# Optimization experiments

Hardware: AMD Instinct MI355X
Metric: run time of the kernel (lower is better)

Reference implementation:

```python
"""Hybrid decoder trunk: DEPTH post-norm (DeepNorm) layers, each a single mixer sub-layer
with parallel head groups (Hymba-style).

Each layer reads x of shape (BATCH, SEQ, D_MODEL) through ONE combined input projection.
Its columns are partitioned into:
  * a DSA sparse-attention head group: MLA-style queries, a shared low-rank kv latent,
    lightning-indexer queries, keys and head weights, and a SiLU gate;
  * an S5 diagonal state-space channel group: SSM input channels and a SiLU gate.
The gated branch outputs are concatenated over head groups and passed through ONE output
projection. The result is then x <- LayerNorm(alpha * x + y).

Input:  x (BATCH, SEQ, D_MODEL) float32, plus per-layer parameters stacked on a leading DEPTH axis.
Output: (BATCH, SEQ, D_MODEL).
"""
import math
import jax, jax.numpy as jnp
from jax import lax

D_MODEL = 1024
BATCH = 16
SEQ = 4096
DEPTH = 4

D_MIX = D_MODEL
ATT_HEADS = 8
ATT_HEAD_DIM = 64
ATT_WIDTH = ATT_HEADS * ATT_HEAD_DIM
KV_LATENT = 128
IDX_HEADS = 8
IDX_DIM = 32
TOPK_MAX = 256
Q_BLOCK = 128
SSM_WIDTH = D_MIX - ATT_WIDTH
GROUP_CH = 16
N_GROUPS = SSM_WIDTH // GROUP_CH
STATE = 64
DT_MIN = 0.001
DT_MAX = 0.1
LN_EPS = 1e-5
RMS_EPS = 1e-6
DEEPNORM_ALPHA = (2 * DEPTH) ** 0.25
DEEPNORM_BETA = (8 * DEPTH) ** -0.25
SPLITS = (ATT_WIDTH, KV_LATENT, IDX_HEADS * IDX_DIM, IDX_DIM, IDX_HEADS, ATT_WIDTH, SSM_WIDTH, SSM_WIDTH)
D_IN = sum(SPLITS)


def _split_points():
    pts, acc = [], 0
    for s in SPLITS[:-1]:
        acc += s
        pts.append(acc)
    return pts


def layer_norm(x, g, b):
    xf = x.astype(jnp.float32)
    mu = jnp.mean(xf, axis=-1, keepdims=True)
    var = jnp.mean(jnp.square(xf - mu), axis=-1, keepdims=True)
    y = (xf - mu) * lax.rsqrt(var + LN_EPS) * g.astype(jnp.float32) + b.astype(jnp.float32)
    return y.astype(x.dtype)


def rms_norm(x, g):
    xf = x.astype(jnp.float32)
    y = xf * lax.rsqrt(jnp.mean(jnp.square(xf), axis=-1, keepdims=True) + RMS_EPS)
    return y * g.astype(jnp.float32)


def dsa_attention(q, c_kv, q_idx, k_idx, w_idx, kv_g, w_uk, w_uv):
    '''Causal DSA sparse attention.

    A lightning indexer scores every visible key: I[t,s] = sum_h w[t,h] relu(q_idx[t,h].k_idx[s]).
    Each query keeps its top-k admissible keys, gathers their shared latent, and runs
    MLA-style multi-head attention on the gathered latents (keys absorbed via w_uk,
    values via w_uv).
    Shapes: q (B,S,ATT_WIDTH), c_kv (B,S,KV_LATENT), q_idx (B,S,IDX_HEADS*IDX_DIM),
    k_idx (B,S,IDX_DIM), w_idx (B,S,IDX_HEADS). Returns (B,S,ATT_WIDTH).
    '''
    bsz, seq, _ = q.shape
    n_sel = min(TOPK_MAX, seq // 4)
    n_blk = seq // Q_BLOCK
    c = rms_norm(c_kv, kv_g)
    qh = q.reshape(bsz, seq, ATT_HEADS, ATT_HEAD_DIM)
    q_lat = jnp.einsum('bshd,hcd->bshc', qh, w_uk).astype(jnp.float32) * (ATT_HEAD_DIM ** -0.5)
    qi = q_idx.reshape(bsz, seq, IDX_HEADS, IDX_DIM).astype(jnp.float32) * (IDX_DIM ** -0.5)
    ki = k_idx.astype(jnp.float32)
    wi = w_idx.astype(jnp.float32) * (IDX_HEADS ** -0.5)
    key_pos = jnp.arange(seq, dtype=jnp.int32)
    neg = jnp.finfo(jnp.float32).min

    def to_blocks(a):
        return jnp.moveaxis(a.reshape(bsz, n_blk, Q_BLOCK, *a.shape[2:]), 1, 0)

    def block(args):
        blk, ql_b, qi_b, wi_b = args
        q_pos = blk * Q_BLOCK + jnp.arange(Q_BLOCK, dtype=jnp.int32)
        causal = key_pos[None, :] <= q_pos[:, None]
        idx_logits = jnp.einsum('bthd,bsd->bths', qi_b, ki)
        index_score = jnp.einsum('bths,bth->bts', jax.nn.relu(idx_logits), wi_b)
        index_score = jnp.where(causal[None], index_score, neg)
        _, sel = lax.top_k(index_score, n_sel)
        valid = sel <= q_pos[None, :, None]
        c_sel = jax.vmap(lambda cb, ib: cb[ib])(c, sel)
        s = jnp.einsum('bthc,btkc->bthk', ql_b, c_sel)
        s = jnp.where(valid[:, :, None, :], s, neg)
        p = jax.nn.softmax(s, axis=-1)
        return jnp.einsum('bthk,btkc->bthc', p, c_sel)

    o_lat = lax.map(block, (jnp.arange(n_blk, dtype=jnp.int32), to_blocks(q_lat), to_blocks(qi), to_blocks(wi)))
    o_lat = jnp.moveaxis(o_lat, 0, 1).reshape(bsz, seq, ATT_HEADS, KV_LATENT)
    out = jnp.einsum('bshc,hcd->bshd', o_lat.astype(w_uv.dtype), w_uv)
    return out.reshape(bsz, seq, ATT_WIDTH).astype(q.dtype)


def _ssm_combine(e_i, e_j):
    a_i, b_i = e_i
    a_j, b_j = e_j
    return a_j * a_i, a_j * b_i + b_j


def s5_branch(u, log_dt, a_re, a_im, b_re, b_im, c_re, c_im, d_skip, w_glu, b_glu):
    '''S5 layer with channel groups of GROUP_CH, each driving one STATE-dim complex diagonal state (MIMO).

    ZOH discretisation: A_bar = exp(L dt), B_bar = (A_bar - 1) / L * B.
    x_t = A_bar x_{t-1} + B_bar u_t, via an associative scan over positions.
    y_t = Re(C x_t) + D u_t, then GELU and a GLU. u: (B,S,SSM_WIDTH) -> (B,S,SSM_WIDTH).
    '''
    bsz, seq, _ = u.shape
    f32 = jnp.float32
    u32 = u.astype(f32).reshape(bsz, seq, N_GROUPS, GROUP_CH)
    lam = lax.complex(a_re.astype(f32), a_im.astype(f32))
    dt = jnp.exp(log_dt.astype(f32))[:, None]
    a_bar = jnp.exp(lam * dt)
    b_bar = ((a_bar - 1.0) / lam)[..., None] * lax.complex(b_re.astype(f32), b_im.astype(f32))
    c_mat = lax.complex(c_re.astype(f32), c_im.astype(f32))
    bu = jnp.einsum('bsgc,gpc->bsgp', u32.astype(jnp.complex64), b_bar)
    a_seq = jnp.broadcast_to(a_bar[None, None], (1, seq, N_GROUPS, STATE))
    _, states = lax.associative_scan(_ssm_combine, (a_seq, bu), axis=1)
    y = jnp.einsum('bsgp,gcp->bsgc', states, c_mat).real + d_skip.astype(f32) * u32
    y = jax.nn.gelu(y.reshape(bsz, seq, SSM_WIDTH))
    h = jnp.einsum('bsc,ce->bse', y, w_glu.astype(f32)) + b_glu.astype(f32)
    val, gate = jnp.split(h, 2, axis=-1)
    return (val * jax.nn.sigmoid(gate)).astype(u.dtype)


def hybrid_layer(x, w_in, kv_g, w_uk, w_uv, log_dt, a_re, a_im, b_re, b_im, c_re, c_im, d_skip, w_glu, b_glu, w_out, ln_g, ln_b):
    proj = jnp.einsum('bsd,de->bse', x, w_in)
    q, c_kv, q_idx, k_idx, w_idx, gate_a, u, gate_s = jnp.split(proj, _split_points(), axis=-1)
    att = dsa_attention(q, c_kv, q_idx, k_idx, w_idx, kv_g, w_uk, w_uv)
    ssm = s5_branch(u, log_dt, a_re, a_im, b_re, b_im, c_re, c_im, d_skip, w_glu, b_glu)
    mixed = jnp.concatenate([att * jax.nn.silu(gate_a), ssm * jax.nn.silu(gate_s)], axis=-1)
    y = jnp.einsum('bse,ed->bsd', mixed, w_out)
    return layer_norm(DEEPNORM_ALPHA * x + y, ln_g, ln_b)


def setup_inputs(seed: int = 0) -> dict:
    key = jax.random.key(seed)
    ks = jax.random.split(key, 19)
    f = jnp.float32
    L = DEPTH
    nrm = jax.random.normal
    x = nrm(ks[0], (BATCH, SEQ, D_MODEL), f)
    w_in = nrm(ks[1], (L, D_MODEL, D_IN), f) * (D_MODEL ** -0.5)
    kv_norm_g = 1.0 + 0.1 * nrm(ks[2], (L, KV_LATENT), f)
    w_uk = nrm(ks[3], (L, ATT_HEADS, KV_LATENT, ATT_HEAD_DIM), f) * (KV_LATENT ** -0.5)
    w_uv = nrm(ks[4], (L, ATT_HEADS, KV_LATENT, ATT_HEAD_DIM), f) * (KV_LATENT ** -0.5) * DEEPNORM_BETA
    log_dt = jax.random.uniform(ks[5], (L, N_GROUPS), f, minval=math.log(DT_MIN), maxval=math.log(DT_MAX))
    n = jnp.arange(STATE, dtype=f)
    a_re = -0.5 + 0.01 * nrm(ks[6], (L, N_GROUPS, STATE), f)
    a_im = jnp.pi * n + 0.01 * nrm(ks[7], (L, N_GROUPS, STATE), f)
    b_re = nrm(ks[8], (L, N_GROUPS, STATE, GROUP_CH), f) * ((2 * GROUP_CH) ** -0.5)
    b_im = nrm(ks[9], (L, N_GROUPS, STATE, GROUP_CH), f) * ((2 * GROUP_CH) ** -0.5)
    c_re = nrm(ks[10], (L, N_GROUPS, GROUP_CH, STATE), f) * ((2 * STATE) ** -0.5)
    c_im = nrm(ks[11], (L, N_GROUPS, GROUP_CH, STATE), f) * ((2 * STATE) ** -0.5)
    d_skip = nrm(ks[12], (L, N_GROUPS, GROUP_CH), f)
    w_glu = nrm(ks[13], (L, SSM_WIDTH, 2 * SSM_WIDTH), f) * (SSM_WIDTH ** -0.5)
    b_glu = 0.01 * nrm(ks[14], (L, 2 * SSM_WIDTH), f)
    w_out = nrm(ks[15], (L, D_MIX, D_MODEL), f) * (D_MIX ** -0.5) * DEEPNORM_BETA
    ln_g = 1.0 + 0.1 * nrm(ks[16], (L, D_MODEL), f)
    ln_b = 0.01 * nrm(ks[17], (L, D_MODEL), f)
    return {'x': x, 'w_in': w_in, 'kv_norm_g': kv_norm_g, 'w_uk': w_uk, 'w_uv': w_uv,
            'log_dt': log_dt, 'a_re': a_re, 'a_im': a_im, 'b_re': b_re, 'b_im': b_im,
            'c_re': c_re, 'c_im': c_im, 'd_skip': d_skip, 'w_glu': w_glu, 'b_glu': b_glu,
            'w_out': w_out, 'ln_g': ln_g, 'ln_b': ln_b}


def reference(x, w_in, kv_norm_g, w_uk, w_uv, log_dt, a_re, a_im, b_re, b_im, c_re, c_im, d_skip, w_glu, b_glu, w_out, ln_g, ln_b):
    h = x
    for l in range(DEPTH):
        h = hybrid_layer(h, w_in[l], kv_norm_g[l], w_uk[l], w_uv[l], log_dt[l], a_re[l], a_im[l],
                         b_re[l], b_im[l], c_re[l], c_im[l], d_skip[l], w_glu[l], b_glu[l],
                         w_out[l], ln_g[l], ln_b[l])
    return h
```

## Files before the change

### kernel.hip

```cpp
#include <hip/hip_runtime.h>
#include <hip/hip_bf16.h>
#include <hip/hip_cooperative_groups.h>
#include <cstdio>
namespace cg = cooperative_groups;

typedef __attribute__((ext_vector_type(8))) short bf16x8;
typedef __attribute__((ext_vector_type(4))) short s16x4;
typedef __attribute__((ext_vector_type(4))) float f32x4;
typedef __attribute__((ext_vector_type(16))) float f32x16;
typedef unsigned short u16;
typedef unsigned long long u64;

#define NTOK 65536
#define SEQL 4096
#define NBATCH 16
#define DM 1024
#define DIN 2472
#define NPAD 2560
#define DEPTH 4
#define NGRP 32
#define TCH 16
#define NCHUNK 4096
#define ALPHA 1.681792830507429f
#define SMEM_BYTES 151552
#define NTHR 512
#define NWV 8
#define REG_STRIDE 18944
#define KROW 272

#define MiB (1024ull * 1024ull)
#define OFF_XB    (0ull)
#define OFF_QB    (128 * MiB)
#define OFF_CKV   (192 * MiB)
#define OFF_CN    (224 * MiB)
#define OFF_QI    (240 * MiB)
#define OFF_KI    (272 * MiB)
#define OFF_WI    (276 * MiB)
#define OFF_SGA   (278 * MiB)
#define OFF_SGS   (342 * MiB)
#define OFF_UGM   (406 * MiB)
#define OFF_QL    (470 * MiB)
#define OFF_S     (598 * MiB)
#define OFF_STATS (662 * MiB)
#define OFF_WINT  (663 * MiB)
#define OFF_WOUTT (683 * MiB)
#define OFF_WGLUT (691 * MiB)
#define OFF_WUK   (695 * MiB)
#define OFF_WUVP  (696 * MiB)
#define OFF_OP1   (697 * MiB)
#define OFF_OP2   (705 * MiB)
#define OFF_AT    (729 * MiB)

struct Params {
  const float *x, *w_in, *kvg, *w_uk, *w_uv, *log_dt, *a_re, *a_im, *b_re, *b_im, *c_re, *c_im, *d_skip, *w_glu, *b_glu, *w_out, *ln_g, *ln_b;
  float* out;
  char* ws;
  int phase_lo, phase_hi;
};

struct Ctx { int tid, bid, G; };
#define OPAQUE_V(x) asm volatile("" : "+v"(x))
#define OPAQUE_S(x) asm volatile("" : "+s"(x))

__device__ __forceinline__ u16 f2bf(float f) {
  unsigned u = __float_as_uint(f);
  u += 0x7fffu + ((u >> 16) & 1u);
  return (u16)(u >> 16);
}
__device__ __forceinline__ float bf2f(u16 h) { return __uint_as_float(((unsigned)h) << 16); }
typedef __attribute__((ext_vector_type(2))) __bf16 bf16x2_t;
typedef __attribute__((ext_vector_type(2))) float f32x2_t;
__device__ __forceinline__ unsigned pack2(float a, float b) {
  f32x2_t v = {a, b};
  bf16x2_t r = __builtin_convertvector(v, bf16x2_t);
  return *(unsigned*)&r;
}
__device__ __forceinline__ float sigmoid_fast(float v) { return __builtin_amdgcn_rcpf(1.f + __builtin_amdgcn_exp2f(-1.4426950408889634f * v)); }
__device__ __forceinline__ float silu_f(float v) { return v * sigmoid_fast(v); }
__device__ __forceinline__ float gelu_tanh(float y) {
  float t = 0.7978845608028654f * (y + 0.044715f * y * y * y);
  return y * sigmoid_fast(2.f * t);
}

struct GemmDesc {
  const u16* A; const u16* A2; const u16* Bt;
  long a_bs, a2_bs, b_bs;
  int lda, lda2, ldb, ksplit;
  int M, N, K, nbatch;
};

#define LDT 72
#define CLD 260

__device__ __forceinline__ void run_epilogue(const Params& p, int l, int epi, int b, int row0, int col0, int tid, const float* sC, int ncols);

__device__ __forceinline__ void gemm_phase(const Ctx& cx, const GemmDesc& d, int epi, const Params& p, int l, char* smem) {
  const int tid = cx.tid, lane = tid & 63, wid = __builtin_amdgcn_readfirstlane(tid >> 6), wr = wid >> 2, wc = wid & 3;
  const int nM = d.M >> 8, nN = (d.N + 255) >> 8, nk = d.K >> 6;
  const int T = d.nbatch * nM * nN;
  const int G = cx.G, bid = cx.bid;
  int start, step, end;
  if ((G & 7) == 0) {
    int per = G >> 3, chunk = (T + 7) >> 3, xcd = bid & 7;
    start = xcd * chunk + (bid >> 3); step = per; end = min(T, (xcd + 1) * chunk);
  } else { start = bid; step = G; end = T; }
  const int lrow = lane >> 3;
  const int lsrc0 = ((lane & 7) ^ ((lane >> 4) & 7)) * 8;
  const int lsrc1 = ((lane & 7) ^ ((4 + (lane >> 4)) & 7)) * 8;
  const int fsw = (lane >> 1) & 7;
  const int ncols = min(256, d.N);
  const bool active = wc * 64 < ncols;
  for (int t = start; t < end; t += step) {
    const int n = t % nN; const int r = t / nN; const int m = r % nM; const int b = r / nM;
    const u16* Ab = d.A + (long)b * d.a_bs + (long)(m * 256) * d.lda;
    const u16* A2b = d.A2 ? d.A2 + (long)b * d.a2_bs + (long)(m * 256) * d.lda2 : nullptr;
    const u16* Bb = d.Bt + (long)b * d.b_bs + (long)(n * 256) * d.ldb;
    f32x4 acc[8][4];
#pragma unroll
    for (int i = 0; i < 8; ++i)
#pragma unroll
      for (int j = 0; j < 4; ++j) acc[i][j] = (f32x4){0.f, 0.f, 0.f, 0.f};
#define STAGE(kt_, s_) do { \
      const int k0_ = (kt_) * 64; \
      const u16* ap_; long ld_; \
      if (k0_ < d.ksplit) { ap_ = Ab + k0_; ld_ = d.lda; } else { ap_ = A2b + (k0_ - d.ksplit); ld_ = d.lda2; } \
      char* sa_ = smem + (s_) * 65536; \
      _Pragma("unroll") for (int j = 0; j < 4; ++j) { \
        const int g_ = wid * 4 + j;     \
        const int ls_ = (j & 1) ? lsrc1 : lsrc0; \
        __builtin_amdgcn_global_load_lds((const unsigned*)(ap_ + (long)(g_ * 8 + lrow) * ld_ + ls_), \
                                         (unsigned*)(sa_ + g_ * 1024 + lane * 16), 16, 0, 0); \
        const int br_ = (g_ * 8 + lrow) & (ncols - 1);     \
        __builtin_amdgcn_global_load_lds((const unsigned*)(Bb + (long)br_ * d.ldb + k0_ + ls_), \
                                         (unsigned*)(sa_ + 32768 + g_ * 1024 + lane * 16), 16, 0, 0); \
      } \
    } while (0)
    __syncthreads();
    STAGE(0, 0);
    asm volatile("s_waitcnt vmcnt(0)" ::: "memory");
    __builtin_amdgcn_s_barrier();
    const int arow = (wr * 128 + (lane & 15)) * 128, brow = 32768 + (wc * 64 + (lane & 15)) * 128;
    for (int kt = 0; kt < nk; ++kt) {
      const int s = kt & 1;
      if (kt + 1 < nk) STAGE(kt + 1, s ^ 1);
      if (active) {
        const char* sb = smem + s * 65536;
#pragma unroll 1
        for (int kh = 0; kh < 2; ++kh) {
          bf16x8 fa[8], fb[4];
          const int co = (((4 * kh + (lane >> 4)) ^ fsw) * 16);
#pragma unroll
          for (int nt = 0; nt < 4; ++nt) fb[nt] = *(const bf16x8*)(sb + brow + nt * 16 * 128 + co);
          fa[0] = *(const bf16x8*)(sb + arow + co);
          fa[1] = *(const bf16x8*)(sb + arow + 16 * 128 + co);
          __builtin_amdgcn_sched_barrier(0);
          acc[0][0] = __builtin_amdgcn_mfma_f32_16x16x32_bf16(fb[0], fa[0], acc[0][0], 0, 0, 0);
          __builtin_amdgcn_sched_barrier(0);
#pragma unroll
          for (int mt = 2; mt < 8; ++mt) fa[mt] = *(const bf16x8*)(sb + arow + mt * 16 * 128 + co);
          __builtin_amdgcn_sched_barrier(0);
#pragma unroll
          for (int nt = 1; nt < 4; ++nt)
            acc[0][nt] = __builtin_amdgcn_mfma_f32_16x16x32_bf16(fb[nt], fa[0], acc[0][nt], 0, 0, 0);
#pragma unroll
          for (int nt = 0; nt < 4; ++nt)
            acc[1][nt] = __builtin_amdgcn_mfma_f32_16x16x32_bf16(fb[nt], fa[1], acc[1][nt], 0, 0, 0);
          __builtin_amdgcn_sched_barrier(0);
#pragma unroll
          for (int mt = 2; mt < 8; ++mt)
#pragma unroll
            for (int nt = 0; nt < 4; ++nt)
              acc[mt][nt] = __builtin_amdgcn_mfma_f32_16x16x32_bf16(fb[nt], fa[mt], acc[mt][nt], 0, 0, 0);
          __builtin_amdgcn_sched_barrier(0);
        }
      }
      asm volatile("s_waitcnt vmcnt(0)" ::: "memory");
      __builtin_amdgcn_s_barrier();
    }
    float* sC = (float*)smem;
#pragma unroll
    for (int q = 0; q < 2; ++q) {
      if (q) __syncthreads();
      if (active) {
#pragma unroll
        for (int mt2 = 0; mt2 < 4; ++mt2)
#pragma unroll
          for (int nt = 0; nt < 4; ++nt)
            *(f32x4*)(sC + (wr * 64 + mt2 * 16 + (lane & 15)) * CLD + wc * 64 + nt * 16 + 4 * (lane >> 4)) = acc[4 * q + mt2][nt];
      }
      __syncthreads();
      run_epilogue(p, l, epi, b, m * 256 + q * 64, n * 256, tid, sC, ncols);
    }
  }
}

__device__ __forceinline__ uint2 pack4(float4 v) {
  uint2 pk;
  pk.x = pack2(v.x, v.y);
  pk.y = pack2(v.z, v.w);
  return pk;
}
__device__ __forceinline__ float4 unpack4(uint2 u) {
  float4 v;
  v.x = __uint_as_float(u.x << 16); v.y = __uint_as_float(u.x & 0xffff0000u);
  v.z = __uint_as_float(u.y << 16); v.w = __uint_as_float(u.y & 0xffff0000u);
  return v;
}
template <class F>
__device__ __forceinline__ void epi_each(int row0, int col0, int tid, const float* sC, int ncols, const F& f) {
#pragma unroll 2
  for (int j = 0; j < 16; ++j) {
    const int e = tid + NTHR * j;
    const int r = e >> 6, c = (e & 63) * 4;
    if (c < ncols) {
      const float4 v = *(const float4*)(sC + r * CLD + c);
      f(row0 + r + (r & 64), col0 + c, v);
    }
  }
}

struct EpiInProj {
  u16 *qb, *qi, *ki, *sga, *sgs, *ugm, *cn; float *wi; const float* kvg;
  __device__ __forceinline__ void run(int b, int row0, int col0, int tid, const float* sC, int ncols) const {
    const EpiInProj& s = *this;
    if (col0 == 512) {
      const int lane = tid & 63;
      const float4 gv = *(const float4*)(s.kvg + (lane & 31) * 4);
#pragma unroll 2
      for (int j = 0; j < 16; ++j) {
        const int e = tid + NTHR * j;
        const int r = e >> 6, c = (e & 63) * 4;
        const float4 v = *(const float4*)(sC + r * CLD + c);
        const long row = row0 + r + (r & 64);
        float ss = v.x * v.x + v.y * v.y + v.z * v.z + v.w * v.w;
        ss += __shfl_xor(ss, 16); ss += __shfl_xor(ss, 8); ss += __shfl_xor(ss, 4); ss += __shfl_xor(ss, 2); ss += __shfl_xor(ss, 1);
        if (c < 128) {
          const float rs = rsqrtf(ss * (1.f / 128.f) + 1e-6f);
          float4 w; w.x = v.x * rs * gv.x; w.y = v.y * rs * gv.y; w.z = v.z * rs * gv.z; w.w = v.w * rs * gv.w;
          *(uint2*)(s.cn + row * 128 + c) = pack4(w);
        } else {
          *(uint2*)(s.qi + row * 256 + (c - 128)) = pack4(v);
        }
      }
      return;
    }
    epi_each(row0, col0, tid, sC, ncols, [&](int row, int col, float4 v) {
      if (col < 512) *(uint2*)(s.qb + (long)row * 512 + col) = pack4(v);
      else if (col < 896) *(uint2*)(s.qi + (long)row * 256 + (col - 640)) = pack4(v);
      else if (col < 928) *(uint2*)(s.ki + (long)row * 32 + (col - 896)) = pack4(v);
      else if (col < 936) { float4 w = v; w.x *= 0.0625f; w.y *= 0.0625f; w.z *= 0.0625f; w.w *= 0.0625f; *(float4*)(s.wi + (long)row * 8 + (col - 928)) = w; }
      else if (col < 1024) {}
      else if (col < 1536) { float4 w; w.x = silu_f(v.x); w.y = silu_f(v.y); w.z = silu_f(v.z); w.w = silu_f(v.w); *(uint2*)(s.sga + (long)row * 512 + (col - 1024)) = pack4(w); }
      else if (col < 2048) { int cc = col - 1536; *(uint2*)(s.ugm + ((long)(cc >> 4) * NTOK + row) * 16 + (cc & 15)) = pack4(v); }
      else { float4 w; w.x = silu_f(v.x); w.y = silu_f(v.y); w.z = silu_f(v.z); w.w = silu_f(v.w); *(uint2*)(s.sgs + (long)row * 512 + (col - 2048)) = pack4(w); }
    });
  }
};
struct EpiQlat {
  u16* ql;
  __device__ __forceinline__ void run(int b, int row0, int col0, int tid, const float* sC, int ncols) const {
    u16* o = ql;
    epi_each(row0, col0, tid, sC, ncols, [&](int row, int col, float4 v) { *(uint2*)(o + (long)row * 1024 + b * 128 + col) = pack4(v); });
  }
};
struct EpiS {
  float* S;
  __device__ __forceinline__ void run(int b, int row0, int col0, int tid, const float* sC, int ncols) const {
    float* o = S;
    epi_each(row0, col0, tid, sC, ncols, [&](int row, int col, float4 v) { *(float4*)(o + ((long)b * NCHUNK + row) * 128 + col) = v; });
  }
};
struct EpiUv {
  const u16* sga; u16* mixed;
  __device__ __forceinline__ void run(int b, int row0, int col0, int tid, const float* sC, int ncols) const {
    const u16* g = sga; u16* o = mixed;
    epi_each(row0, col0, tid, sC, ncols, [&](int row, int col, float4 v) {
      int c2 = b * 128 + col;
      float4 gv = unpack4(*(const uint2*)(g + (long)row * 512 + c2));
      float4 w; w.x = v.x * gv.x; w.y = v.y * gv.y; w.z = v.z * gv.z; w.w = v.w * gv.w;
      *(uint2*)(o + (long)row * 1024 + c2) = pack4(w);
    });
  }
};
struct EpiY {
  const u16* ugm; const float* dsk; u16* yact;
  __device__ __forceinline__ void run(int b, int row0, int col0, int tid, const float* sC, int ncols) const {
    const u16* u = ugm; const float* dd = dsk; u16* o = yact;
    epi_each(row0, col0, tid, sC, ncols, [&](int row, int col, float4 v) {
      int t = col >> 4, c = col & 15;
      long token = (long)row * TCH + t;
      float4 uv = unpack4(*(const uint2*)(u + ((long)b * NTOK + token) * 16 + c));
      float4 dv = *(const float4*)(dd + b * 16 + c);
      float4 w;
      w.x = gelu_tanh(v.x + dv.x * uv.x); w.y = gelu_tanh(v.y + dv.y * uv.y);
      w.z = gelu_tanh(v.z + dv.z * uv.z); w.w = gelu_tanh(v.w + dv.w * uv.w);
      *(uint2*)(o + token * 512 + b * 16 + c) = pack4(w);
    });
  }
};
struct EpiGlu {
  const u16* sgs; const float* bglu; u16* mixed;
  __device__ __forceinline__ void run(int b, int row0, int col0, int tid, const float* sC, int ncols) const {
#pragma unroll 2
    for (int jj = 0; jj < 8; ++jj) {
      const int e = tid + NTHR * jj;
      const int r = e >> 5, q = e & 31, gi = q >> 3, qq = q & 7;
      const float4 va = *(const float4*)(sC + r * CLD + gi * 64 + qq * 4);
      const float4 ga = *(const float4*)(sC + r * CLD + gi * 64 + 32 + qq * 4);
      const int j = (col0 >> 1) + gi * 32 + qq * 4;
      const long row = row0 + r + (r & 64);
      const float4 bv = *(const float4*)(bglu + j), bg = *(const float4*)(bglu + 512 + j);
      const float4 sg = unpack4(*(const uint2*)(sgs + row * 512 + j));
      float4 w;
      w.x = (va.x + bv.x) * sigmoid_fast(ga.x + bg.x) * sg.x;
      w.y = (va.y + bv.y) * sigmoid_fast(ga.y + bg.y) * sg.y;
      w.z = (va.z + bv.z) * sigmoid_fast(ga.z + bg.z) * sg.z;
      w.w = (va.w + bv.w) * sigmoid_fast(ga.w + bg.w) * sg.w;
      *(uint2*)(mixed + row * 1024 + 512 + j) = pack4(w);
    }
  }
};
struct EpiOut {
  const float* xin; float* z; const float* stats; const float* g; const float* bb; int first;
  __device__ __forceinline__ void run(int b, int row0, int col0, int tid, const float* sC, int ncols) const {
    const EpiOut& s = *this;
    epi_each(row0, col0, tid, sC, ncols, [&](int row, int col, float4 v) {
      long idx = (long)row * 1024 + col;
      float4 xp;
      if (s.first) xp = *(const float4*)(s.xin + idx);
      else {
        float mu = s.stats[2 * row], rs = s.stats[2 * row + 1];
        float4 zo = *(const float4*)(s.z + idx), gv = *(const float4*)(s.g + col), bv = *(const float4*)(s.bb + col);
        xp.x = (zo.x - mu) * rs * gv.x + bv.x; xp.y = (zo.y - mu) * rs * gv.y + bv.y;
        xp.z = (zo.z - mu) * rs * gv.z + bv.z; xp.w = (zo.w - mu) * rs * gv.w + bv.w;
      }
      float4 o; o.x = ALPHA * xp.x + v.x; o.y = ALPHA * xp.y + v.y; o.z = ALPHA * xp.z + v.z; o.w = ALPHA * xp.w + v.w;
      *(float4*)(s.z + idx) = o;
    });
  }
};

template <class CM>
__device__ __forceinline__ void transpose_tile(const Ctx& cx, const float* src, int sld, u16* dst, int dld, int k0, int n0, const CM& colmap, char* smem) {
  float* tile = (float*)smem;
  const int tid = cx.tid;
  __syncthreads();
  for (int e = tid; e < 4096; e += NTHR) {
    int kk = e >> 6, nn = e & 63;
    int sc = colmap(n0 + nn);
    tile[kk * 65 + nn] = sc >= 0 ? src[(long)(k0 + kk) * sld + sc] : 0.f;
  }
  __syncthreads();
  for (int e = tid; e < 4096; e += NTHR) {
    int nn = e >> 6, kk = e & 63;
    dst[(long)(n0 + nn) * dld + k0 + kk] = f2bf(tile[kk * 65 + nn]);
  }
}

__device__ __forceinline__ void ssm_ops(const Ctx& cx, const Params& p, int l, int g, char* smem) {
  float* ap = (float*)smem;
  float* bbm = ap + 17 * 64 * 2;
  float* ccm = bbm + 64 * 16 * 2;
  float* kj = ccm + 16 * 64 * 2;
  const int tid = cx.tid;
  const int lg = l * NGRP + g;
  __syncthreads();
  if (tid < 64) {
    const int pp = tid;
    float dt = expf(p.log_dt[lg]);
    float lr = p.a_re[lg * 64 + pp], li = p.a_im[lg * 64 + pp];
    for (int j = 0; j <= 16; ++j) {
      float mag = expf(lr * dt * (float)j);
      float sn, cs; sincosf(li * dt * (float)j, &sn, &cs);
      ap[(j * 64 + pp) * 2] = mag * cs; ap[(j * 64 + pp) * 2 + 1] = mag * sn;
    }
    float ar = ap[(1 * 64 + pp) * 2], ai = ap[(1 * 64 + pp) * 2 + 1];
    float den = lr * lr + li * li;
    float cr = ((ar - 1.f) * lr + ai * li) / den;
    float ci = (ai * lr - (ar - 1.f) * li) / den;
    for (int c = 0; c < 16; ++c) {
      float br = p.b_re[((long)lg * 64 + pp) * 16 + c], bi = p.b_im[((long)lg * 64 + pp) * 16 + c];
      bbm[(pp * 16 + c) * 2] = cr * br - ci * bi;
      bbm[(pp * 16 + c) * 2 + 1] = cr * bi + ci * br;
    }
    float* at = (float*)(p.ws + OFF_AT) + ((long)lg * 64 + pp) * 2;
    at[0] = ap[(16 * 64 + pp) * 2]; at[1] = ap[(16 * 64 + pp) * 2 + 1];
  }
  for (int e = tid; e < 1024; e += NTHR) {
    ccm[e * 2] = p.c_re[(long)lg * 1024 + e];
    ccm[e * 2 + 1] = p.c_im[(long)lg * 1024 + e];
  }
  __syncthreads();
  for (int e = tid; e < 4096; e += NTHR) {
    int j = e >> 8, cp = (e >> 4) & 15, c = e & 15;
    float s = 0.f;
    for (int pp = 0; pp < 64; ++pp) {
      float c_r = ccm[(cp * 64 + pp) * 2], c_i = ccm[(cp * 64 + pp) * 2 + 1];
      float a_r = ap[(j * 64 + pp) * 2], a_i = ap[(j * 64 + pp) * 2 + 1];
      float er = c_r * a_r - c_i * a_i, ei = c_r * a_i + c_i * a_r;
      s += er * bbm[(pp * 16 + c) * 2] - ei * bbm[(pp * 16 + c) * 2 + 1];
    }
    kj[e] = s;
  }
  __syncthreads();
  u16* op2 = (u16*)(p.ws + OFF_OP2) + (long)lg * 256 * 384;
  for (int e = tid; e < 256 * 384; e += NTHR) {
    int n = e / 384, k = e - n * 384;
    int t = n >> 4, cp = n & 15;
    float v;
    if (k < 256) {
      int s = k >> 4, c = k & 15;
      v = (s <= t) ? kj[((t - s) * 16 + cp) * 16 + c] : 0.f;
    } else {
      int j = k - 256, pp = j & 63;
      float c_r = ccm[(cp * 64 + pp) * 2], c_i = ccm[(cp * 64 + pp) * 2 + 1];
      float a_r = ap[((t + 1) * 64 + pp) * 2], a_i = ap[((t + 1) * 64 + pp) * 2 + 1];
      v = (j < 64) ? (c_r * a_r - c_i * a_i) : -(c_r * a_i + c_i * a_r);
    }
    op2[e] = f2bf(v);
  }
  u16* op1 = (u16*)(p.ws + OFF_OP1) + (long)lg * 128 * 256;
  for (int e = tid; e < 128 * 256; e += NTHR) {
    int j = e >> 8, k = e & 255;
    int pp = j & 63, s = k >> 4, c = k & 15;
    float a_r = ap[((15 - s) * 64 + pp) * 2], a_i = ap[((15 - s) * 64 + pp) * 2 + 1];
    float b_r = bbm[(pp * 16 + c) * 2], b_i = bbm[(pp * 16 + c) * 2 + 1];
    float v = (j < 64) ? (a_r * b_r - a_i * b_i) : (a_r * b_i + a_i * b_r);
    op1[e] = f2bf(v);
  }
}

__device__ __forceinline__ void prologue_phase(const Ctx& cx, const Params& p, char* smem) {
  const int G = cx.G, bid = cx.bid, tid = cx.tid;
  for (int it = bid; it < DEPTH * NGRP; it += G) ssm_ops(cx, p, it / NGRP, it % NGRP, smem);
  for (int it = bid; it < DEPTH * 16 * 40; it += G) {
    int l = it / 640, r = it % 640, kt = r / 40, ntile = r % 40;
    transpose_tile(cx, p.w_in + (long)l * DM * DIN, DIN, (u16*)(p.ws + OFF_WINT) + (long)l * NPAD * DM, DM, kt * 64, ntile * 64,
                   [](int n) { return n < 936 ? n : (n < 1024 ? -1 : n - 88); }, smem);
  }
  for (int it = bid; it < DEPTH * 256; it += G) {
    int l = it >> 8, r = it & 255, kt = r >> 4, ntile = r & 15;
    transpose_tile(cx, p.w_out + (long)l * DM * DM, DM, (u16*)(p.ws + OFF_WOUTT) + (long)l * DM * DM, DM, kt * 64, ntile * 64,
                   [](int n) { return n; }, smem);
  }
  for (int it = bid; it < DEPTH * 128; it += G) {
    int l = it >> 7, r = it & 127, kt = r >> 4, ntile = r & 15;
    transpose_tile(cx, p.w_glu + (long)l * 512 * 1024, 1024, (u16*)(p.ws + OFF_WGLUT) + (long)l * 1024 * 512, 512, kt * 64, ntile * 64,
                   [](int n) { return ((n >> 5) & 1) * 512 + (n >> 6) * 32 + (n & 31); }, smem);
  }
  const long gtid = (long)bid * NTHR + tid, gsz = (long)G * NTHR;
  {
    u16* o = (u16*)(p.ws + OFF_WUK);
    for (long e = gtid; e < (long)DEPTH * 8 * 128 * 64; e += gsz) o[e] = f2bf(0.125f * 1.4426950408889634f * p.w_uk[e]);
  }
  {
    u16* o = (u16*)(p.ws + OFF_WUVP);
    for (long e = gtid; e < (long)DEPTH * 4 * 128 * 256; e += gsz) {
      int k = e & 255, n = (e >> 8) & 127, j = (e >> 15) & 3, l = (int)(e >> 17);
      int hh = n >> 6, dd = n & 63, hh2 = k >> 7, c = k & 127;
// ... 300 lines not shown
        }
      }
    }
    {
      const long token = tokbase + t;
      const int hd = lane & 15, g4 = lane >> 4;
      bf16x8 qf[4];
#pragma unroll
      for (int ks = 0; ks < 4; ++ks) {
        if (hd < 8) qf[ks] = *(const bf16x8*)(ql + token * 1024 + hd * 128 + 32 * ks + 8 * g4);
        else { for (int e = 0; e < 8; ++e) qf[ks][e] = 0; }
      }
      const int nch = (count + 31) >> 5;
      f32x4 o[8];
#pragma unroll
      for (int c = 0; c < 8; ++c) o[c] = (f32x4){0.f, 0.f, 0.f, 0.f};
      float mrun = -1e30f, lsum = 0.f;
      const int qd = (lane & 15) >> 2, pq = lane & 3;
      bf16x8 kr[8];
#define LOADK32(JJ) do { \
        _Pragma("unroll") for (int j = 0; j < 8; ++j) { \
          const int key_ = sel[32 * (JJ) + 4 * j + g4]; \
          kr[j] = *(const bf16x8*)(cn + (tokbase + key_) * 128 + 8 * hd); \
        } } while (0)
      LOADK32(0);
      for (int jj = 0; jj < nch; ++jj) {
#pragma unroll
        for (int j = 0; j < 8; ++j) *(bf16x8*)(reg + (4 * j + g4) * KROW + hd * 16) = kr[j];
        __builtin_amdgcn_sched_barrier(0);
        if (jj + 1 < nch) LOADK32(jj + 1);
        __builtin_amdgcn_sched_barrier(0);
        f32x4 sacc[2];
#pragma unroll
        for (int tt = 0; tt < 2; ++tt) {
          sacc[tt] = (f32x4){0.f, 0.f, 0.f, 0.f};
#pragma unroll
          for (int ks = 0; ks < 4; ++ks) {
            const bf16x8 kfr = *(const bf16x8*)(reg + (16 * tt + hd) * KROW + (32 * ks + 8 * g4) * 2);
            sacc[tt] = __builtin_amdgcn_mfma_f32_16x16x32_bf16(kfr, qf[ks], sacc[tt], 0, 0, 0);
          }
        }
        if (32 * jj + 32 > count) {
#pragma unroll
          for (int tt = 0; tt < 2; ++tt)
#pragma unroll
            for (int i = 0; i < 4; ++i) {
              const int slot = 32 * jj + 16 * tt + 4 * g4 + i;
              if (slot >= count) sacc[tt][i] = -1e30f;
            }
        }
        float mloc = fmaxf(fmaxf(fmaxf(sacc[0][0], sacc[0][1]), fmaxf(sacc[0][2], sacc[0][3])),
                           fmaxf(fmaxf(sacc[1][0], sacc[1][1]), fmaxf(sacc[1][2], sacc[1][3])));
        mloc = fmaxf(mloc, __shfl_xor(mloc, 16));
        mloc = fmaxf(mloc, __shfl_xor(mloc, 32));
        const float mnew = fmaxf(mrun, mloc);
        const float alpha = __builtin_amdgcn_exp2f(mrun - mnew);
        mrun = mnew;
        float pv[8];
#pragma unroll
        for (int tt = 0; tt < 2; ++tt)
#pragma unroll
          for (int i = 0; i < 4; ++i) pv[tt * 4 + i] = __builtin_amdgcn_exp2f(sacc[tt][i] - mnew);
        const float ps = ((pv[0] + pv[1]) + (pv[2] + pv[3])) + ((pv[4] + pv[5]) + (pv[6] + pv[7]));
        bf16x8 pb;
        {
          unsigned* pw = (unsigned*)&pb;
          pw[0] = pack2(pv[0], pv[1]); pw[1] = pack2(pv[2], pv[3]); pw[2] = pack2(pv[4], pv[5]); pw[3] = pack2(pv[6], pv[7]);
        }
        lsum = lsum * alpha + ps;
#pragma unroll
        for (int c = 0; c < 8; ++c) { o[c][0] *= alpha; o[c][1] *= alpha; o[c][2] *= alpha; o[c][3] *= alpha; }
#pragma unroll
        for (int c = 0; c < 8; ++c) {
          const unsigned a_lo = (unsigned)(size_t)(reg) ;
          (void)a_lo;
          s16x4 lo = __builtin_amdgcn_ds_read_tr16_b64_v4i16(
              (s16x4 __attribute__((address_space(3)))*)(reg + (4 * g4 + qd) * KROW + (16 * c + 4 * pq) * 2));
          s16x4 hi = __builtin_amdgcn_ds_read_tr16_b64_v4i16(
              (s16x4 __attribute__((address_space(3)))*)(reg + (16 + 4 * g4 + qd) * KROW + (16 * c + 4 * pq) * 2));
          bf16x8 vf;
          vf[0] = lo[0]; vf[1] = lo[1]; vf[2] = lo[2]; vf[3] = lo[3];
          vf[4] = hi[0]; vf[5] = hi[1]; vf[6] = hi[2]; vf[7] = hi[3];
          o[c] = __builtin_amdgcn_mfma_f32_16x16x32_bf16(vf, pb, o[c], 0, 0, 0);
        }
      }
      lsum += __shfl_xor(lsum, 16);
      lsum += __shfl_xor(lsum, 32);
      const float inv = 1.f / lsum;
      if (hd < 8) {
#pragma unroll
        for (int c = 0; c < 8; ++c) {
          uint2 pk;
          pk.x = pack2(o[c][0] * inv, o[c][1] * inv);
          pk.y = pack2(o[c][2] * inv, o[c][3] * inv);
          *(uint2*)(ql + token * 1024 + hd * 128 + 16 * c + 4 * g4) = pk;
        }
      }
    }
  }
}

__device__ __forceinline__ void run_epilogue(const Params& p, int l, int epi, int b, int row0, int col0, int tid, const float* sC, int ncols) {
  char* ws = p.ws;
  switch (epi) {
    case 0: { EpiInProj e{(u16*)(ws + OFF_QB), (u16*)(ws + OFF_QI), (u16*)(ws + OFF_KI), (u16*)(ws + OFF_SGA), (u16*)(ws + OFF_SGS),
                          (u16*)(ws + OFF_UGM), (u16*)(ws + OFF_CN), (float*)(ws + OFF_WI), p.kvg + l * 128};
              e.run(b, row0, col0, tid, sC, ncols); } break;
    case 1: { EpiQlat e{(u16*)(ws + OFF_QL)}; e.run(b, row0, col0, tid, sC, ncols); } break;
    case 2: { EpiS e{(float*)(ws + OFF_S)}; e.run(b, row0, col0, tid, sC, ncols); } break;
    case 3: { EpiUv e{(const u16*)(ws + OFF_SGA), (u16*)(ws + OFF_XB)}; e.run(b, row0, col0, tid, sC, ncols); } break;
    case 4: { EpiY e{(const u16*)(ws + OFF_UGM), p.d_skip + l * 512, (u16*)(ws + OFF_QB)}; e.run(b, row0, col0, tid, sC, ncols); } break;
    case 5: { EpiGlu e{(const u16*)(ws + OFF_SGS), p.b_glu + l * 1024, (u16*)(ws + OFF_XB)}; e.run(b, row0, col0, tid, sC, ncols); } break;
    default: { EpiOut e{p.x, p.out, (const float*)(ws + OFF_STATS), p.ln_g + (l > 0 ? l - 1 : 0) * DM, p.ln_b + (l > 0 ? l - 1 : 0) * DM, l == 0 ? 1 : 0};
               e.run(b, row0, col0, tid, sC, ncols); } break;
  }
}

__device__ __forceinline__ void make_desc(GemmDesc& d, const Params& p, int l, int op) {
  char* ws = p.ws;
  d.A2 = nullptr; d.a2_bs = 0; d.lda2 = 0; d.ksplit = 1 << 30;
  switch (op) {
    case 0:
      d.A = (const u16*)(ws + OFF_XB); d.lda = DM; d.a_bs = 0;
      d.Bt = (const u16*)(ws + OFF_WINT) + (long)l * NPAD * DM; d.ldb = DM; d.b_bs = 0;
      d.M = NTOK; d.N = NPAD; d.K = DM; d.nbatch = 1; break;
    case 1:
      d.A = (const u16*)(ws + OFF_QB); d.lda = 512; d.a_bs = 64;
      d.Bt = (const u16*)(ws + OFF_WUK) + (long)l * 8 * 128 * 64; d.ldb = 64; d.b_bs = 128 * 64;
      d.M = NTOK; d.N = 128; d.K = 64; d.nbatch = 8; break;
    case 2:
      d.A = (const u16*)(ws + OFF_UGM); d.lda = 256; d.a_bs = (long)NTOK * 16;
      d.Bt = (const u16*)(ws + OFF_OP1) + (long)l * NGRP * 128 * 256; d.ldb = 256; d.b_bs = 128 * 256;
      d.M = NCHUNK; d.N = 128; d.K = 256; d.nbatch = NGRP; break;
    case 3:
      d.A = (const u16*)(ws + OFF_QL); d.lda = 1024; d.a_bs = 256;
      d.Bt = (const u16*)(ws + OFF_WUVP) + (long)l * 4 * 128 * 256; d.ldb = 256; d.b_bs = 128 * 256;
      d.M = NTOK; d.N = 128; d.K = 256; d.nbatch = 4; break;
    case 4:
      d.A = (const u16*)(ws + OFF_UGM); d.lda = 256; d.a_bs = (long)NTOK * 16;
      d.A2 = (const u16*)(ws + OFF_CKV); d.lda2 = 128; d.a2_bs = (long)NCHUNK * 128; d.ksplit = 256;
      d.Bt = (const u16*)(ws + OFF_OP2) + (long)l * NGRP * 256 * 384; d.ldb = 384; d.b_bs = 256 * 384;
      d.M = NCHUNK; d.N = 256; d.K = 384; d.nbatch = NGRP; break;
    case 5:
      d.A = (const u16*)(ws + OFF_QB); d.lda = 512; d.a_bs = 0;
      d.Bt = (const u16*)(ws + OFF_WGLUT) + (long)l * 1024 * 512; d.ldb = 512; d.b_bs = 0;
      d.M = NTOK; d.N = 1024; d.K = 512; d.nbatch = 1; break;
    default:
      d.A = (const u16*)(ws + OFF_XB); d.lda = DM; d.a_bs = 0;
      d.Bt = (const u16*)(ws + OFF_WOUTT) + (long)l * DM * DM; d.ldb = DM; d.b_bs = 0;
      d.M = NTOK; d.N = DM; d.K = DM; d.nbatch = 1; break;
  }
}

__device__ __forceinline__ void run_phase(const Params& p, int ph, char* smem) {
  Ctx cx; cx.tid = threadIdx.x; cx.bid = blockIdx.x; cx.G = gridDim.x;
  OPAQUE_V(cx.tid); OPAQUE_S(cx.bid); OPAQUE_S(cx.G);
  if (ph == 0) { prologue_phase(cx, p, smem); return; }
  const int l = (ph - 1) / 7, s = (ph - 1) % 7;
  int op0 = -1, nops = 0;
  if (s == 0) { op0 = 0; nops = 1; }
  else if (s == 1) { op0 = 1; nops = 2; }
  else if (s == 3) { op0 = 3; nops = 2; }
  else if (s == 4) { op0 = 5; nops = 1; }
  else if (s == 5) { op0 = 6; nops = 1; }
  for (int i = 0; i < nops; ++i) {
    GemmDesc d;
    make_desc(d, p, l, op0 + i);
    gemm_phase(cx, d, op0 + i, p, l, smem);
  }

  if (s == 2) { scan_pass(cx, p, l); attn_phase(cx, p, smem); }
  if (s == 6) layernorm_pass(cx, p, l);
}

__global__ void __launch_bounds__(NTHR, 2) hymba_megakernel(Params p) {
  __shared__ __attribute__((aligned(16))) char smem[SMEM_BYTES];
  cg::grid_group grid = cg::this_grid();
  for (int ph = p.phase_lo; ph < p.phase_hi; ++ph) {
    run_phase(p, ph, smem);
    if (ph + 1 < p.phase_hi) grid.sync();
  }
}

#ifndef MULTI_LAUNCH
#define MULTI_LAUNCH 0
#endif

extern "C" void kernel_launch(void* const* d_in, const int* in_sizes, int n_in, void* d_out, int out_size, void* d_ws, size_t ws_size,
                              hipStream_t stream) {
  static int grid_blocks = 0;
  if (!grid_blocks) {
    int dev = 0, cus = 0, per_cu = 0;
    hipGetDevice(&dev);
    hipDeviceGetAttribute(&cus, hipDeviceAttributeMultiprocessorCount, dev);
    hipOccupancyMaxActiveBlocksPerMultiprocessor(&per_cu, hymba_megakernel, NTHR, 0);
    if (per_cu > 1) per_cu = 1;
    if (per_cu < 1) per_cu = 1;
    grid_blocks = cus * per_cu;
  }
  Params p{};
  p.x = (const float*)d_in[0]; p.w_in = (const float*)d_in[1]; p.kvg = (const float*)d_in[2]; p.w_uk = (const float*)d_in[3];
  p.w_uv = (const float*)d_in[4]; p.log_dt = (const float*)d_in[5]; p.a_re = (const float*)d_in[6]; p.a_im = (const float*)d_in[7];
  p.b_re = (const float*)d_in[8]; p.b_im = (const float*)d_in[9]; p.c_re = (const float*)d_in[10]; p.c_im = (const float*)d_in[11];
  p.d_skip = (const float*)d_in[12]; p.w_glu = (const float*)d_in[13]; p.b_glu = (const float*)d_in[14]; p.w_out = (const float*)d_in[15];
  p.ln_g = (const float*)d_in[16]; p.ln_b = (const float*)d_in[17];
  p.out = (float*)d_out; p.ws = (char*)d_ws;
  const int nph = 1 + 7 * DEPTH;
#if MULTI_LAUNCH
  for (int ph = 0; ph < nph; ++ph) {
    p.phase_lo = ph; p.phase_hi = ph + 1;
    hipLaunchKernelGGL(hymba_megakernel, dim3(grid_blocks), dim3(NTHR), 0, stream, p);
  }
#else
  p.phase_lo = 0; p.phase_hi = nph;
  void* args[] = {&p};
  hipError_t e = hipLaunchCooperativeKernel((void*)hymba_megakernel, dim3(grid_blocks), dim3(NTHR), args, 0, stream);
  if (e != hipSuccess) fprintf(stderr, "cooperative launch failed: %s (grid %d)\n", hipGetErrorString(e), grid_blocks);
#endif
}
```

Before: 8.717 ms.

## Prefetch next GEMM tile during epilogue and split C staging into halves

```diff
diff --git a/kernel.hip b/kernel.hip
--- a/kernel.hip
+++ b/kernel.hip
@@ -90,7 +90,7 @@
 };
 
 #define LDT 72
-#define CLD 260
+#define CLD 132
 
 __device__ __forceinline__ void run_epilogue(const Params& p, int l, int epi, int b, int row0, int col0, int tid, const float* sC, int ncols);
 
@@ -110,11 +110,17 @@
   const int fsw = (lane >> 1) & 7;
   const int ncols = min(256, d.N);
   const bool active = wc * 64 < ncols;
+  bool prefetched = false;
   for (int t = start; t < end; t += step) {
-    const int n = t % nN; const int r = t / nN; const int m = r % nM; const int b = r / nM;
-    const u16* Ab = d.A + (long)b * d.a_bs + (long)(m * 256) * d.lda;
-    const u16* A2b = d.A2 ? d.A2 + (long)b * d.a2_bs + (long)(m * 256) * d.lda2 : nullptr;
-    const u16* Bb = d.Bt + (long)b * d.b_bs + (long)(n * 256) * d.ldb;
+#define TILE_DECODE(t_, m_, n_, b_, Ab_, A2b_, Bb_) do { \
+      const int grp_ = (t_) / (4 * nN), rem_ = (t_) - grp_ * (4 * nN); \
+      n_ = rem_ >> 2; const int r_ = grp_ * 4 + (rem_ & 3); m_ = r_ % nM; b_ = r_ / nM; \
+      Ab_ = d.A + (long)b_ * d.a_bs + (long)(m_ * 256) * d.lda; \
+      A2b_ = d.A2 ? d.A2 + (long)b_ * d.a2_bs + (long)(m_ * 256) * d.lda2 : nullptr; \
+      Bb_ = d.Bt + (long)b_ * d.b_bs + (long)(n_ * 256) * d.ldb; \
+    } while (0)
+    int m, n, b; const u16 *Ab, *A2b, *Bb;
+    TILE_DECODE(t, m, n, b, Ab, A2b, Bb);
     f32x4 acc[8][4];
 #pragma unroll
     for (int i = 0; i < 8; ++i)
@@ -136,7 +142,7 @@
       } \
     } while (0)
     __syncthreads();
-    STAGE(0, 0);
+    if (!prefetched) STAGE(0, 0);
     asm volatile("s_waitcnt vmcnt(0)" ::: "memory");
     __builtin_amdgcn_s_barrier();
     const int arow = (wr * 128 + (lane & 15)) * 128, brow = 32768 + (wc * 64 + (lane & 15)) * 128;
@@ -177,20 +183,31 @@
       asm volatile("s_waitcnt vmcnt(0)" ::: "memory");
       __builtin_amdgcn_s_barrier();
     }
-    float* sC = (float*)smem;
-#pragma unroll
-    for (int q = 0; q < 2; ++q) {
-      if (q) __syncthreads();
-      if (active) {
-#pragma unroll
-        for (int mt2 = 0; mt2 < 4; ++mt2)
-#pragma unroll
-          for (int nt = 0; nt < 4; ++nt)
-            *(f32x4*)(sC + (wr * 64 + mt2 * 16 + (lane & 15)) * CLD + wc * 64 + nt * 16 + 4 * (lane >> 4)) = acc[4 * q + mt2][nt];
-      }
-      __syncthreads();
-      run_epilogue(p, l, epi, b, m * 256 + q * 64, n * 256, tid, sC, ncols);
-    }
+    const int m_cur = m, n_cur = n, b_cur = b;
+    prefetched = false;
+    if (t + step < end && (nk & 1) == 0) {
+      TILE_DECODE(t + step, m, n, b, Ab, A2b, Bb);
+      STAGE(0, 0);
+      prefetched = true;
+    }
+    float* sC = (float*)(smem + 65536);
+#pragma unroll
+    for (int q = 0; q < 2; ++q)
+#pragma unroll
+      for (int ch = 0; ch < 2; ++ch) {
+        if (ch * 128 < ncols) {
+          if (q | ch) __syncthreads();
+          if (active && (wc >> 1) == ch) {
+#pragma unroll
+            for (int mt2 = 0; mt2 < 4; ++mt2)
+#pragma unroll
+              for (int nt = 0; nt < 4; ++nt)
+                *(f32x4*)(sC + (wr * 64 + mt2 * 16 + (lane & 15)) * CLD + (wc & 1) * 64 + nt * 16 + 4 * (lane >> 4)) = acc[4 * q + mt2][nt];
+          }
+          __syncthreads();
+          run_epilogue(p, l, epi, b_cur, m_cur * 256 + q * 64, n_cur * 256 + ch * 128, tid, sC, 128);
+        }
+      }
   }
 }
 
@@ -209,13 +226,11 @@
 template <class F>
 __device__ __forceinline__ void epi_each(int row0, int col0, int tid, const float* sC, int ncols, const F& f) {
 #pragma unroll 2
-  for (int j = 0; j < 16; ++j) {
+  for (int j = 0; j < 8; ++j) {
     const int e = tid + NTHR * j;
-    const int r = e >> 6, c = (e & 63) * 4;
-    if (c < ncols) {
-      const float4 v = *(const float4*)(sC + r * CLD + c);
-      f(row0 + r + (r & 64), col0 + c, v);
-    }
+    const int r = e >> 5, c = (e & 31) * 4;
+    const float4 v = *(const float4*)(sC + r * CLD + c);
+    f(row0 + r + (r & 64), col0 + c, v);
   }
 }
 
@@ -227,20 +242,16 @@
       const int lane = tid & 63;
       const float4 gv = *(const float4*)(s.kvg + (lane & 31) * 4);
 #pragma unroll 2
-      for (int j = 0; j < 16; ++j) {
+      for (int j = 0; j < 8; ++j) {
         const int e = tid + NTHR * j;
-        const int r = e >> 6, c = (e & 63) * 4;
+        const int r = e >> 5, c = (e & 31) * 4;
         const float4 v = *(const float4*)(sC + r * CLD + c);
         const long row = row0 + r + (r & 64);
         float ss = v.x * v.x + v.y * v.y + v.z * v.z + v.w * v.w;
         ss += __shfl_xor(ss, 16); ss += __shfl_xor(ss, 8); ss += __shfl_xor(ss, 4); ss += __shfl_xor(ss, 2); ss += __shfl_xor(ss, 1);
-        if (c < 128) {
-          const float rs = rsqrtf(ss * (1.f / 128.f) + 1e-6f);
-          float4 w; w.x = v.x * rs * gv.x; w.y = v.y * rs * gv.y; w.z = v.z * rs * gv.z; w.w = v.w * rs * gv.w;
-          *(uint2*)(s.cn + row * 128 + c) = pack4(w);
-        } else {
-          *(uint2*)(s.qi + row * 256 + (c - 128)) = pack4(v);
-        }
+        const float rs = rsqrtf(ss * (1.f / 128.f) + 1e-6f);
+        float4 w; w.x = v.x * rs * gv.x; w.y = v.y * rs * gv.y; w.z = v.z * rs * gv.z; w.w = v.w * rs * gv.w;
+        *(uint2*)(s.cn + row * 128 + c) = pack4(w);
       }
       return;
     }
@@ -302,9 +313,9 @@
   const u16* sgs; const float* bglu; u16* mixed;
   __device__ __forceinline__ void run(int b, int row0, int col0, int tid, const float* sC, int ncols) const {
 #pragma unroll 2
-    for (int jj = 0; jj < 8; ++jj) {
+    for (int jj = 0; jj < 4; ++jj) {
       const int e = tid + NTHR * jj;
-      const int r = e >> 5, q = e & 31, gi = q >> 3, qq = q & 7;
+      const int r = e >> 4, q = e & 15, gi = q >> 3, qq = q & 7;
       const float4 va = *(const float4*)(sC + r * CLD + gi * 64 + qq * 4);
       const float4 ga = *(const float4*)(sC + r * CLD + gi * 64 + 32 + qq * 4);
       const int j = (col0 >> 1) + gi * 32 + qq * 4;
@@ -911,8 +922,12 @@
   }
 }
 
-__device__ __forceinline__ void run_phase(const Params& p, int ph, char* smem) {
-  Ctx cx; cx.tid = threadIdx.x; cx.bid = blockIdx.x; cx.G = gridDim.x;
+__device__ __forceinline__ void run_phase(const Params& p, int ph, int wid0, char* smem) {
+  Ctx cx; cx.bid = blockIdx.x; cx.G = gridDim.x;
+  {
+    int wid_s = wid0; OPAQUE_S(wid_s);
+    cx.tid = wid_s * 64 + (int)__builtin_amdgcn_mbcnt_hi(~0u, __builtin_amdgcn_mbcnt_lo(~0u, 0u));
+  }
   OPAQUE_V(cx.tid); OPAQUE_S(cx.bid); OPAQUE_S(cx.G);
   if (ph == 0) { prologue_phase(cx, p, smem); return; }
   const int l = (ph - 1) / 7, s = (ph - 1) % 7;
@@ -935,8 +950,9 @@
 __global__ void __launch_bounds__(NTHR, 2) hymba_megakernel(Params p) {
   __shared__ __attribute__((aligned(16))) char smem[SMEM_BYTES];
   cg::grid_group grid = cg::this_grid();
+  const int wid0 = __builtin_amdgcn_readfirstlane((int)(threadIdx.x >> 6));
   for (int ph = p.phase_lo; ph < p.phase_hi; ++ph) {
-    run_phase(p, ph, smem);
+    run_phase(p, ph, wid0, smem);
     if (ph + 1 < p.phase_hi) grid.sync();
   }
 }
```

After: 8.541 ms. 1.02x faster.
